# Performance work log

Hardware: AMD Instinct MI355X
Metric: run time of the kernel (lower is better)

Reference implementation:

```python
"""Hybrid interleaved decoder trunk: 4 post-norm (DeepNorm) layers with adaLN conditioning.

Layer i uses token mixer (i mod 2) alone: even layers use DeepSeek-V3-style multi-head latent
attention (low-rank q / kv latents, decoupled shared rotary key, causal softmax); odd layers use
the HGRN2 gated linear recurrence with state expansion (chunkwise form, learned per-layer forget-gate
lower bound that grows with depth, output gate). Every token mixer is followed by a dense SwiGLU FFN.
Each sub-layer: h = x*(1+scale)+shift ; x = LayerNorm(alpha*x + (1+gate)*sublayer(h)),
where (shift, scale, gate) = Linear(silu(c)).

Inputs : x (BATCH, SEQ, D_MODEL) float32, c (BATCH, D_MODEL) float32,
         positions (BATCH, SEQ) int32 absolute token positions (rotary), plus parameters.
Output : (BATCH, SEQ, D_MODEL).
"""
import jax, jax.numpy as jnp
from jax import lax

D_MODEL = 1024
BATCH = 16
SEQ = 2048
DEPTH = 4

N_MIXERS = 2
N_MLA = (DEPTH + 1) // 2
N_HGRN = DEPTH // 2

MLA_HEADS = 16
QK_NOPE = 64
QK_ROPE = 32
V_HEAD = 64
Q_LORA = 768
KV_LORA = 256
ROPE_THETA = 10000.0
Q_BLOCK = 128

HGRN_EXPAND = 128
HGRN_HEADS = D_MODEL // HGRN_EXPAND
HGRN_V = D_MODEL // HGRN_HEADS
HGRN_CHUNK = 64

D_FF = -(-8 * D_MODEL // (3 * 256)) * 256

ALPHA = (2.0 * DEPTH) ** 0.25
BETA = (8.0 * DEPTH) ** -0.25
LN_EPS = 1e-5
RMS_EPS = 1e-6


def layer_norm(x, g, b):
    xf = x.astype(jnp.float32)
    mu = jnp.mean(xf, -1, keepdims=True)
    var = jnp.mean(jnp.square(xf - mu), -1, keepdims=True)
    return ((xf - mu) * lax.rsqrt(var + LN_EPS) * g + b).astype(x.dtype)


def rms_norm(x, g):
    xf = x.astype(jnp.float32)
    ms = jnp.mean(jnp.square(xf), -1, keepdims=True)
    return (xf * lax.rsqrt(ms + RMS_EPS) * g).astype(x.dtype)


def rope_cos_sin(positions):
    inv_freq = ROPE_THETA ** (-jnp.arange(0, QK_ROPE, 2, dtype=jnp.float32) / QK_ROPE)
    ang = positions.astype(jnp.float32)[..., None] * inv_freq
    return jnp.cos(ang), jnp.sin(ang)


def apply_rope(x, cos, sin):
    x1, x2 = jnp.split(x.astype(jnp.float32), 2, axis=-1)
    return jnp.concatenate([x1 * cos - x2 * sin, x1 * sin + x2 * cos], -1).astype(x.dtype)


def causal_mla_attention(q_nope, q_rope, k_nope, k_rope, v):
    S = q_nope.shape[1]
    scale = (QK_NOPE + QK_ROPE) ** -0.5
    neg = jnp.finfo(jnp.float32).min
    outs = []
    for blk in range(S // Q_BLOCK):
        q0 = blk * Q_BLOCK
        kend = q0 + Q_BLOCK
        s = (jnp.einsum('bqhd,bkhd->bhqk', q_nope[:, q0:kend], k_nope[:, :kend])
             + jnp.einsum('bqhr,bkr->bhqk', q_rope[:, q0:kend], k_rope[:, :kend]))
        s = s.astype(jnp.float32) * scale
        mask = (q0 + jnp.arange(Q_BLOCK))[:, None] >= jnp.arange(kend)[None, :]
        p = jax.nn.softmax(jnp.where(mask, s, neg), axis=-1).astype(v.dtype)
        outs.append(jnp.einsum('bhqk,bkhd->bqhd', p, v[:, :kend]))
    return jnp.concatenate(outs, axis=1)


def mla(h, cos, sin, w_in, q_norm_g, w_qb, kv_norm_g, w_kvb, w_o):
    B, S, _ = h.shape
    proj = h @ w_in
    q_lat, kv_lat, k_rope = jnp.split(proj, [Q_LORA, Q_LORA + KV_LORA], axis=-1)
    q = (rms_norm(q_lat, q_norm_g) @ w_qb).reshape(B, S, MLA_HEADS, QK_NOPE + QK_ROPE)
    kv = (rms_norm(kv_lat, kv_norm_g) @ w_kvb).reshape(B, S, MLA_HEADS, QK_NOPE + V_HEAD)
    q_nope, q_rope = jnp.split(q, [QK_NOPE], axis=-1)
    k_nope, v = jnp.split(kv, [QK_NOPE], axis=-1)
    q_rope = apply_rope(q_rope, cos[:, :, None, :], sin[:, :, None, :])
    k_rope = apply_rope(k_rope, cos, sin)
    o = causal_mla_attention(q_nope, q_rope, k_nope, k_rope, v)
    return o.reshape(B, S, MLA_HEADS * V_HEAD) @ w_o


def chunk_gated_recurrence(q, k, v, log_f):
    B, S, H, K = q.shape
    V = v.shape[-1]
    C = HGRN_CHUNK
    N = S // C

    def to_chunks(t):
        return t.reshape(B, N, C, H, t.shape[-1]).transpose(1, 0, 3, 2, 4)

    causal = jnp.tril(jnp.ones((C, C), dtype=bool))[:, :, None]

    def step(state, inp):
        q_c, k_c, v_c, g_c = inp
        b = jnp.cumsum(g_c, axis=-2)
        diff = b[..., :, None, :] - b[..., None, :, :]
        decay = jnp.where(causal, jnp.exp(jnp.where(causal, diff, 0.0)), 0.0)
        attn = jnp.einsum('bhtk,bhsk,bhtsk->bhts', q_c, k_c, decay)
        o = (jnp.einsum('bhts,bhsv->bhtv', attn, v_c)
             + jnp.einsum('bhtk,bhkv->bhtv', q_c * jnp.exp(b), state))
        b_last = b[..., -1:, :]
        state = (jnp.exp(b_last[..., 0, :])[..., None] * state
                 + jnp.einsum('bhsk,bhsv->bhkv', k_c * jnp.exp(b_last - b), v_c))
        return state, o

    state0 = jnp.zeros((B, H, K, V), jnp.float32)
    _, o = lax.scan(step, state0, (to_chunks(q), to_chunks(k), to_chunks(v), to_chunks(log_f)))
    return o.transpose(1, 0, 3, 2, 4).reshape(B, S, H, V)


def hgrn2(h, lb, w_in, g_norm_g, w_o):
    B, S, _ = h.shape
    HK = HGRN_HEADS * HGRN_EXPAND
    HV = HGRN_HEADS * HGRN_V
    q, fx, i, g = jnp.split(h @ w_in, [HK, 2 * HK, 2 * HK + HV], axis=-1)
    q = jax.nn.silu(q.astype(jnp.float32)).reshape(B, S, HGRN_HEADS, HGRN_EXPAND)
    fx = fx.astype(jnp.float32).reshape(B, S, HGRN_HEADS, HGRN_EXPAND)
    lb = lb.astype(jnp.float32).reshape(HGRN_HEADS, HGRN_EXPAND)
    sig = jax.nn.sigmoid(fx)
    f = lb + (1.0 - lb) * sig
    log_f = jnp.log(f)
    k = 1.0 - f
    v = i.astype(jnp.float32).reshape(B, S, HGRN_HEADS, HGRN_V)
    o = chunk_gated_recurrence(q, k, v, log_f)
    o = rms_norm(o, g_norm_g).reshape(B, S, HV).astype(h.dtype)
    return (o * jax.nn.silu(g)) @ w_o


def swiglu(h, w_in, w_out):
    gate, up = jnp.split(h @ w_in, 2, axis=-1)
    return (jax.nn.silu(gate) * up) @ w_out


def ada_mod(c, w, b):
    mod = (jax.nn.silu(c) @ w + b)[:, None, :]
    shift, scale, gate = jnp.split(mod, 3, axis=-1)
    return shift, scale, gate


def _w(k, shape, fan_in, scale=1.0):
    return jax.random.normal(k, shape, jnp.float32) * (scale * fan_in ** -0.5)


def setup_inputs(seed: int = 0) -> dict:
    key = jax.random.key(seed)
    ks = jax.random.split(key, 24)
    D = D_MODEL
    x = jax.random.normal(ks[0], (BATCH, SEQ, D), jnp.float32)
    c = jax.random.normal(ks[1], (BATCH, D), jnp.float32)
    offsets = jax.random.randint(ks[2], (BATCH, 1), 0, 4096, dtype=jnp.int32)
    positions = offsets + jnp.arange(SEQ, dtype=jnp.int32)[None, :]
    mla_w_in = _w(ks[3], (N_MLA, D, Q_LORA + KV_LORA + QK_ROPE), D)
    mla_q_norm = 1.0 + 0.02 * jax.random.normal(ks[4], (N_MLA, Q_LORA), jnp.float32)
    mla_w_qb = _w(ks[5], (N_MLA, Q_LORA, MLA_HEADS * (QK_NOPE + QK_ROPE)), Q_LORA)
    mla_kv_norm = 1.0 + 0.02 * jax.random.normal(ks[6], (N_MLA, KV_LORA), jnp.float32)
    mla_w_kvb = _w(ks[7], (N_MLA, KV_LORA, MLA_HEADS * (QK_NOPE + V_HEAD)), KV_LORA)
    mla_w_o = _w(ks[8], (N_MLA, MLA_HEADS * V_HEAD, D), MLA_HEADS * V_HEAD, BETA)
    hgrn_lb = 0.5 * jax.random.normal(ks[9], (N_HGRN, HGRN_HEADS * HGRN_EXPAND), jnp.float32)
    hgrn_w_in = _w(ks[10], (N_HGRN, D, 2 * HGRN_HEADS * HGRN_EXPAND + HGRN_HEADS * HGRN_V + D), D)
    hgrn_g_norm = 1.0 + 0.02 * jax.random.normal(ks[11], (N_HGRN, HGRN_V), jnp.float32)
    hgrn_w_o = _w(ks[12], (N_HGRN, HGRN_HEADS * HGRN_V, D), HGRN_HEADS * HGRN_V, BETA)
    ffn_w_in = _w(ks[13], (DEPTH, D, 2 * D_FF), D)
    ffn_w_out = _w(ks[14], (DEPTH, D_FF, D), D_FF, BETA)
    ada_w = _w(ks[15], (DEPTH, 2, D, 3 * D), D, 0.1)
    ada_b = 0.01 * jax.random.normal(ks[16], (DEPTH, 2, 3 * D), jnp.float32)
    ln_g = 1.0 + 0.02 * jax.random.normal(ks[17], (DEPTH, 2, D), jnp.float32)
    ln_b = 0.01 * jax.random.normal(ks[18], (DEPTH, 2, D), jnp.float32)
    return {'x': x, 'c': c, 'positions': positions,
            'mla_w_in': mla_w_in, 'mla_q_norm': mla_q_norm, 'mla_w_qb': mla_w_qb,
            'mla_kv_norm': mla_kv_norm, 'mla_w_kvb': mla_w_kvb, 'mla_w_o': mla_w_o,
            'hgrn_lb': hgrn_lb, 'hgrn_w_in': hgrn_w_in, 'hgrn_g_norm': hgrn_g_norm, 'hgrn_w_o': hgrn_w_o,
            'ffn_w_in': ffn_w_in, 'ffn_w_out': ffn_w_out,
            'ada_w': ada_w, 'ada_b': ada_b, 'ln_g': ln_g, 'ln_b': ln_b}


def reference(x, c, positions, mla_w_in, mla_q_norm, mla_w_qb, mla_kv_norm, mla_w_kvb, mla_w_o,
              hgrn_lb, hgrn_w_in, hgrn_g_norm, hgrn_w_o, ffn_w_in, ffn_w_out,
              ada_w, ada_b, ln_g, ln_b):
    cos, sin = rope_cos_sin(positions)
    lb_soft = jax.nn.softmax(hgrn_lb.astype(jnp.float32), axis=0)
    lower_bounds = jnp.cumsum(lb_soft, axis=0) - lb_soft[0]
    for layer in range(DEPTH):
        j = layer // N_MIXERS
        shift, scale, gate = ada_mod(c, ada_w[layer, 0], ada_b[layer, 0])
        h = x * (1.0 + scale) + shift
        if layer % N_MIXERS == 0:
            y = mla(h, cos, sin, mla_w_in[j], mla_q_norm[j], mla_w_qb[j],
                    mla_kv_norm[j], mla_w_kvb[j], mla_w_o[j])
        else:
            y = hgrn2(h, lower_bounds[j], hgrn_w_in[j], hgrn_g_norm[j], hgrn_w_o[j])
        x = layer_norm(ALPHA * x + (1.0 + gate) * y, ln_g[layer, 0], ln_b[layer, 0])
        shift, scale, gate = ada_mod(c, ada_w[layer, 1], ada_b[layer, 1])
        h = x * (1.0 + scale) + shift
        y = swiglu(h, ffn_w_in[layer], ffn_w_out[layer])
        x = layer_norm(ALPHA * x + (1.0 + gate) * y, ln_g[layer, 1], ln_b[layer, 1])
    return x
```

## Files before the change

kernel.hip:

```cpp
#include <hip/hip_runtime.h>
#include <hip/hip_cooperative_groups.h>
#include <cstdio>
#include <cstdint>
#include <cmath>
namespace cg = cooperative_groups;

__device__ __forceinline__ int mk_tid() { int t = (int)threadIdx.x; asm volatile("" : "+v"(t)); return t; }
__device__ __forceinline__ int mk_bid() { int t = (int)blockIdx.x; asm volatile("" : "+s"(t)); return t; }
__device__ __forceinline__ int mk_grid() { int t = (int)gridDim.x; asm volatile("" : "+s"(t)); return t; }
namespace pg8 {
#define PG8_LAS __attribute__((address_space(3)))
typedef unsigned short bf16_t;
typedef short bf16x8 __attribute__((ext_vector_type(8)));
typedef float f32x4 __attribute__((ext_vector_type(4)));
typedef unsigned u32x4 __attribute__((ext_vector_type(4)));
constexpr int BM = 256, BK = 64, HALF = 128, HTB = HALF * BK * 2  , STAGE_BYTES = 8 * HTB, NXCD = 8, WGM = 8;

__host__ __device__ __forceinline__ int lds_byte(int r, int c) { const int st = (r >> 4) * 2 + (c >> 5), rr = r & 15, cc = c & 31, ob = rr * 64 + cc * 2; return st * 1024 + (ob ^ (((ob >> 9) & 1) << 5)); }
__host__ __device__ __forceinline__ void stage_rc(int b, int& R, int& C) { const int st = b / 1024, sb = b % 1024, swz = sb ^ (((sb >> 9) & 1) << 5); R = (st >> 1) * 16 + swz / 64; C = (st & 1) * 32 + (swz % 64) / 2; }
__host__ __device__ __forceinline__ int perm32(int rho) { const int n = rho >> 4, i = rho & 15; return 8 * (i >> 2) + 4 * n + (i & 3); }

struct Unit { int pm, pn; };
struct Gemm { const bf16_t* A; const bf16_t* Bt; int M, N, K; };

// ... 75 lines not shown
            if constexpr (SP2) {
            PG8_LDB(B0, 0, 0); PG8_LDB(B1, 0, 1); PG8_SCHED; PG8_LDA(At, 0, 0); PG8_STAGE(PG8_SA(1, 1), a1 + hstep, voffA);
            PG8_WAIT_V(8); PG8_WAIT_L(0); PG8_BAR; PG8_MMA(0, 0, At, B0); PG8_MMA(0, 1, At, B1); PG8_BAR; PG8_SCHED;
            PG8_LDA(At, 0, 1); PG8_STAGE(PG8_SB(0, 0), b2, voffB); PG8_STAGE(PG8_SB(0, 1), b2 + hstep, voffB); PG8_STAGE(PG8_SA(0, 0), a2, voffA);
            PG8_WAIT_V(8); PG8_WAIT_L(0); PG8_BAR; PG8_MMA(1, 0, At, B0); PG8_MMA(1, 1, At, B1); PG8_BAR; PG8_SCHED;
            PG8_LDB(B0, 1, 0); PG8_LDB(B1, 1, 1); PG8_SCHED; PG8_LDA(At, 1, 0); PG8_STAGE(PG8_SA(0, 1), a2 + hstep, voffA);
            PG8_WAIT_V(8); PG8_WAIT_L(0); PG8_BAR; PG8_MMA(0, 0, At, B0); PG8_MMA(0, 1, At, B1); PG8_BAR; PG8_SCHED;
            PG8_LDA(At, 1, 1); PG8_STAGE(PG8_SB(1, 0), b3, voffB); PG8_STAGE(PG8_SB(1, 1), b3 + hstep, voffB); PG8_STAGE(PG8_SA(1, 0), a3, voffA);
            PG8_WAIT_V(8); PG8_WAIT_L(0); PG8_BAR; PG8_MMA(1, 0, At, B0); PG8_MMA(1, 1, At, B1); PG8_BAR; PG8_SCHED;
            } else {
            PG8_LDB(B0, 0, 0); PG8_SCHED; PG8_LDA(At, 0, 0); PG8_STAGE(PG8_SA(1, 1), a1 + hstep, voffA);
            PG8_WAIT_L(8); PG8_BAR; PG8_WAIT_L(0); PG8_MMA(0, 0, At, B0); PG8_BAR; PG8_SCHED;
            PG8_LDB(B1, 0, 1); PG8_STAGE(PG8_SB(0, 0), b2, voffB);
            PG8_BAR; PG8_WAIT_L(0); PG8_MMA(0, 1, At, B1); PG8_BAR;
            PG8_LDA(At, 0, 1); PG8_STAGE(PG8_SA(0, 0), a2, voffA);
            PG8_BAR; PG8_WAIT_L(0); PG8_MMA(1, 0, At, B0); PG8_BAR; PG8_SCHED;
            PG8_STAGE(PG8_SB(0, 1), b2 + hstep, voffB);
            PG8_WAIT_V(6); PG8_BAR; PG8_MMA(1, 1, At, B1); PG8_BAR;
            PG8_LDB(B0, 1, 0); PG8_SCHED; PG8_LDA(At, 1, 0); PG8_STAGE(PG8_SA(0, 1), a2 + hstep, voffA);
            PG8_WAIT_L(8); PG8_BAR; PG8_WAIT_L(0); PG8_MMA(0, 0, At, B0); PG8_BAR; PG8_SCHED;
            PG8_LDB(B1, 1, 1); PG8_STAGE(PG8_SB(1, 0), b3, voffB);
            PG8_BAR; PG8_WAIT_L(0); PG8_MMA(0, 1, At, B1); PG8_BAR;
            PG8_LDA(At, 1, 1); PG8_STAGE(PG8_SA(1, 0), a3, voffA);
            PG8_BAR; PG8_WAIT_L(0); PG8_MMA(1, 0, At, B0); PG8_BAR; PG8_SCHED;
            PG8_STAGE(PG8_SB(1, 1), b3 + hstep, voffB);
            PG8_WAIT_V(6); PG8_BAR; PG8_MMA(1, 1, At, B1); PG8_BAR;
            }
        }
        if constexpr (ALIGN_EPI) { if (wr == 0) PG8_BAR; }
        if constexpr (!Epi::AFTER_DRAIN) { E(acc, cur, wr, wc, fr, fq); S.done(cur); }
        if (!has_next) break;
#pragma unroll
        for (int a = 0; a < 2; ++a)
#pragma unroll
            for (int b = 0; b < 2; ++b)
#pragma unroll
                for (int m = 0; m < 4; ++m)
#pragma unroll
                    for (int n = 0; n < 2; ++n) acc[a][b][m][n] = (f32x4){0.f, 0.f, 0.f, 0.f};
        cur = nxt; cA = nA; cB = nB; ++ui;
        if constexpr (ALIGN_EPI) { if (wr == 1) PG8_BAR; }
    }
    PG8_WAIT_V(0);
    if constexpr (!ALIGN_EPI) { if (wr == 0) PG8_BAR; }
    PG8_BAR;
    if constexpr (Epi::AFTER_DRAIN) { E.fused(acc, cur, wr, wc, fr, fq, lds, wid, lane); S.done(cur); }
#undef PG8_SA
#undef PG8_SB
#undef PG8_STAGE
#undef PG8_LDA
#undef PG8_LDB
#undef PG8_MMA
#undef PG8_WAIT_V
#undef PG8_WAIT_L
#undef PG8_BAR
#undef PG8_SCHED
}
}

#define LAS __attribute__((address_space(3)))
typedef unsigned short bf16_t;
typedef short bf16x8 __attribute__((ext_vector_type(8)));
typedef short bf16x4 __attribute__((ext_vector_type(4)));
typedef float f32x4 __attribute__((ext_vector_type(4)));
typedef float f32x16 __attribute__((ext_vector_type(16)));
typedef unsigned u32x4 __attribute__((ext_vector_type(4)));
typedef unsigned u32x2 __attribute__((ext_vector_type(2)));

constexpr int M_TOK = 32768, DM = 1024, SEQ = 2048, NB = 16;
constexpr int FF = 2816;
constexpr float ALPHA = 1.681792830507429f;
constexpr float LN_EPS = 1e-5f, RMS_EPS = 1e-6f;
constexpr float QSCALE = 0.10206207261596575f * 1.4426950408889634f;

constexpr size_t MiB = 1u << 20;
constexpr size_t WS_MOD = 0, WS_LB = 3 * MiB / 2, WS_TAB = 2 * MiB;
constexpr size_t W_MWIN = 6 * MiB, W_MWQB = 11 * MiB, W_MWKVB = 31 * MiB / 2, W_MWO = 35 * MiB / 2, W_HWIN = 43 * MiB / 2, W_HWO = 75 * MiB / 2,
                 W_FWIN = 83 * MiB / 2, W_FWOUT = 171 * MiB / 2;
constexpr size_t WS_H = 108 * MiB, WS_R = 172 * MiB;
constexpr size_t R_T = WS_R, R_PROJ = WS_R, R_Q = WS_R, R_LATQ = WS_R + 132 * MiB, R_LATKV = WS_R + 180 * MiB, R_O = WS_R + 132 * MiB,
                 R_KR = WS_R + 196 * MiB, R_KN = WS_R + 198 * MiB, R_VT = WS_R + 262 * MiB;
constexpr size_t R_QS = WS_R, R_LOGF = WS_R + 64 * MiB, R_VV = WS_R + 192 * MiB, R_GS = WS_R + 256 * MiB;
constexpr size_t WS_END = WS_R + 326 * MiB;
constexpr int LDS_BYTES = 131072;

struct Params {
    const float* x; const float* c; const int* pos;
    const float* mla_qn; const float* mla_kvn; const float* hgrn_lb; const float* hgrn_gn;
    const float* ada_w; const float* ada_b; const float* ln_g; const float* ln_b;
    float* X; unsigned char* ws;
    const float* wsrc[8];
    float invf[16];
    int ph_lo, ph_hi;
};
typedef const __attribute__((address_space(4))) Params* ParamsPtr;
struct WType { int K, N, layers, mode; size_t dst; int drows; };
constexpr WType WT[8] = {
    {1024, 1056, 2, 0, W_MWIN, 1280}, {768, 1536, 2, 0, W_MWQB, 1536}, {256, 2048, 2, 2, W_MWKVB, 2048}, {1024, 1024, 2, 0, W_MWO, 1024},
    {1024, 4096, 2, 0, W_HWIN, 4096}, {1024, 1024, 2, 0, W_HWO, 1024}, {1024, 5632, 4, 1, W_FWIN, 5632}, {2816, 1024, 4, 0, W_FWOUT, 1024} };
constexpr int wt_items(int t) { return (WT[t].K / 64) * (WT[t].N / 32); }
constexpr int wt_total() { int s = 0; for (int t = 0; t < 8; ++t) s += wt_items(t) * WT[t].layers; return s; }

__device__ __forceinline__ unsigned pk2(float lo, float hi) { unsigned r; asm volatile("v_cvt_pk_bf16_f32 %0, %1, %2" : "=v"(r) : "v"(lo), "v"(hi)); return r; }
__device__ __forceinline__ float bf2f(unsigned short h) { return __uint_as_float((unsigned)h << 16); }
__device__ __forceinline__ float wave_sum(float v) {
#pragma unroll
    for (int o = 1; o < 64; o <<= 1) v += __shfl_xor(v, o);
    return v;
}
__device__ __forceinline__ float fast_rcp(float x) { return __builtin_amdgcn_rcpf(x); }
__device__ __forceinline__ float sigmoidf_(float x) { return fast_rcp(1.f + __expf(-x)); }
__device__ __forceinline__ float siluf_(float x) { return x * sigmoidf_(x); }
__device__ __forceinline__ int crow(int r, int hi) { return (r & 3) + 8 * (r >> 2) + 4 * hi; }
__device__ __forceinline__ f32x16 mfma32(bf16x8 a, bf16x8 b, f32x16 c) { return __builtin_amdgcn_mfma_f32_32x32x16_bf16(a, b, c, 0, 0, 0); }

struct EpiProj {
    static constexpr bool PERM = false, AFTER_DRAIN = false;
    float* O; int ldc, ncols;
    __device__ __forceinline__ void operator()(const pg8::f32x4 (&acc)[2][2][4][2], const pg8::Unit& u, int wr, int wc, int fr, int fq) const {
        const int row0 = u.pm * 256 + wr * 64 + fr, col0 = u.pn * 256 + wc * 32 + 4 * fq;
#pragma unroll
        for (int ai = 0; ai < 2; ++ai)
#pragma unroll
            for (int m = 0; m < 4; ++m) { float* rp = O + (size_t)(row0 + ai * 128 + m * 16) * ldc;
#pragma unroll
                for (int bj = 0; bj < 2; ++bj)
#pragma unroll
                    for (int n = 0; n < 2; ++n) { const int c = col0 + bj * 128 + n * 16; if (c < ncols) *(f32x4*)(rp + c) = acc[ai][bj][m][n]; } }
    }
};
struct EpiQ {
    static constexpr bool PERM = false, AFTER_DRAIN = false;
    bf16_t* Q; const float* tab;
    __device__ __forceinline__ void operator()(const pg8::f32x4 (&acc)[2][2][4][2], const pg8::Unit& u, int wr, int wc, int fr, int fq) const {
        const int row0 = u.pm * 256 + wr * 64 + fr;
#pragma unroll
        for (int bj = 0; bj < 2; ++bj) {
            const int c0 = u.pn * 256 + bj * 128 + wc * 32; const bool rope = ((c0 >> 5) % 3) == 2;
#pragma unroll
            for (int ai = 0; ai < 2; ++ai)
#pragma unroll
                for (int m = 0; m < 4; ++m) { const int row = row0 + ai * 128 + m * 16;
                    f32x4 v0 = acc[ai][bj][m][0], v1 = acc[ai][bj][m][1];
                    if (rope) { const f32x4 cs = *(const f32x4*)(tab + (size_t)row * 32 + 4 * fq), sn = *(const f32x4*)(tab + (size_t)row * 32 + 16 + 4 * fq);
                        const f32x4 a = v0 * cs - v1 * sn, b = v0 * sn + v1 * cs; v0 = a; v1 = b; }
                    v0 = v0 * QSCALE; v1 = v1 * QSCALE;
                    bf16_t* qp = Q + (size_t)row * 1536 + c0 + 4 * fq;
                    u32x2 w0, w1; w0.x = pk2(v0[0], v0[1]); w0.y = pk2(v0[2], v0[3]); w1.x = pk2(v1[0], v1[1]); w1.y = pk2(v1[2], v1[3]);
                    *(u32x2*)qp = w0; *(u32x2*)(qp + 16) = w1; }
        }
    }
};
struct EpiBf16 {
    static constexpr bool PERM = true, AFTER_DRAIN = false;
    bf16_t* O; int ldc;
    __device__ __forceinline__ void operator()(const pg8::f32x4 (&acc)[2][2][4][2], const pg8::Unit& u, int wr, int wc, int fr, int fq) const {
        const int row0 = u.pm * 256 + wr * 64 + fr, col0 = u.pn * 256 + wc * 32 + 8 * fq;
#pragma unroll
        for (int ai = 0; ai < 2; ++ai)
#pragma unroll
            for (int m = 0; m < 4; ++m) { bf16_t* rp = O + (size_t)(row0 + ai * 128 + m * 16) * ldc + col0;
#pragma unroll
                for (int bj = 0; bj < 2; ++bj) { const f32x4 a0 = acc[ai][bj][m][0], a1 = acc[ai][bj][m][1];
                    u32x4 w; w.x = pk2(a0[0], a0[1]); w.y = pk2(a0[2], a0[3]); w.z = pk2(a1[0], a1[1]); w.w = pk2(a1[2], a1[3]); *(u32x4*)(rp + bj * 128) = w; } }
    }
};
struct EpiVT {
    static constexpr bool PERM = true, AFTER_DRAIN = false;
    bf16_t* VT;
    __device__ __forceinline__ void operator()(const pg8::f32x4 (&acc)[2][2][4][2], const pg8::Unit& u, int wr, int wc, int fr, int fq) const {
        const int row0 = u.pm * 256 + wr * 64 + fr, tok0 = u.pn * 256 + wc * 32 + 8 * fq;
        bf16_t* base = VT + (size_t)(tok0 >> 11) * (1024 * 2048) + (tok0 & 2047);
#pragma unroll
        for (int ai = 0; ai < 2; ++ai)
#pragma unroll
            for (int m = 0; m < 4; ++m) { bf16_t* rp = base + (size_t)(row0 + ai * 128 + m * 16) * 2048;
#pragma unroll
                for (int bj = 0; bj < 2; ++bj) { const f32x4 a0 = acc[ai][bj][m][0], a1 = acc[ai][bj][m][1];
                    u32x4 w; w.x = pk2(a0[0], a0[1]); w.y = pk2(a0[2], a0[3]); w.z = pk2(a1[0], a1[1]); w.w = pk2(a1[2], a1[3]); *(u32x4*)(rp + bj * 128) = w; } }
    }
};
struct EpiResid {
    static constexpr bool PERM = false, AFTER_DRAIN = false;
    float* X; const float* modrow;
    __device__ __forceinline__ void operator()(const pg8::f32x4 (&acc)[2][2][4][2], const pg8::Unit& u, int wr, int wc, int fr, int fq) const {
        const int row0 = u.pm * 256 + wr * 64 + fr, col0 = u.pn * 256 + wc * 32 + 4 * fq;
        const int b = (u.pm * 256) >> 11; const float* gp = modrow + (size_t)b * 3072 + 2048 + col0;
        f32x4 gt[2][2];
#pragma unroll
        for (int bj = 0; bj < 2; ++bj)
#pragma unroll
            for (int n = 0; n < 2; ++n) gt[bj][n] = *(const f32x4*)(gp + bj * 128 + n * 16) + 1.0f;
#pragma unroll
        for (int ai = 0; ai < 2; ++ai)
#pragma unroll
            for (int m = 0; m < 4; ++m) { float* rp = X + (size_t)(row0 + ai * 128 + m * 16) * 1024 + col0;
#pragma unroll
                for (int bj = 0; bj < 2; ++bj)
#pragma unroll
                    for (int n = 0; n < 2; ++n) { f32x4* xp = (f32x4*)(rp + bj * 128 + n * 16); const f32x4 xo = *xp; *xp = xo * ALPHA + gt[bj][n] * acc[ai][bj][m][n]; } }
    }
};
struct EpiSwiGLU {
    static constexpr bool PERM = true, AFTER_DRAIN = false;
    bf16_t* T;
    __device__ __forceinline__ void operator()(const pg8::f32x4 (&acc)[2][2][4][2], const pg8::Unit& u, int wr, int wc, int fr, int fq) const {
        const int row0 = u.pm * 256 + wr * 64 + fr, col0 = u.pn * 128 + wc * 32 + 8 * fq;
#pragma unroll
        for (int ai = 0; ai < 2; ++ai)
#pragma unroll
            for (int m = 0; m < 4; ++m) {
                const f32x4 g0 = acc[ai][0][m][0], g1 = acc[ai][0][m][1], u0 = acc[ai][1][m][0], u1 = acc[ai][1][m][1];
                u32x4 w;
                w.x = pk2(siluf_(g0[0]) * u0[0], siluf_(g0[1]) * u0[1]); w.y = pk2(siluf_(g0[2]) * u0[2], siluf_(g0[3]) * u0[3]);
                w.z = pk2(siluf_(g1[0]) * u1[0], siluf_(g1[1]) * u1[1]); w.w = pk2(siluf_(g1[2]) * u1[2], siluf_(g1[3]) * u1[3]);
                *(u32x4*)(T + (size_t)(row0 + ai * 128 + m * 16) * FF + col0) = w; }
    }
};
struct EpiHgrnIn {
    static constexpr bool PERM = true, AFTER_DRAIN = false;
    bf16_t* QS; float* LOGF; const float* lb;
    __device__ __forceinline__ void operator()(const pg8::f32x4 (&acc)[2][2][4][2], const pg8::Unit& u, int wr, int wc, int fr, int fq) const {
        const int row0 = u.pm * 256 + wr * 64 + fr, region = u.pn >> 2, col0 = (u.pn & 3) * 256 + wc * 32 + 8 * fq;
        if (region == 1) {
#pragma unroll
            for (int bj = 0; bj < 2; ++bj) { const f32x4 l0 = *(const f32x4*)(lb + col0 + bj * 128), l1 = *(const f32x4*)(lb + col0 + bj * 128 + 4);
#pragma unroll
                for (int ai = 0; ai < 2; ++ai)
#pragma unroll
                    for (int m = 0; m < 4; ++m) { float* op = LOGF + (size_t)(row0 + ai * 128 + m * 16) * 1024 + col0 + bj * 128;
                        const f32x4 a0 = acc[ai][bj][m][0], a1 = acc[ai][bj][m][1]; f32x4 r0, r1;
#pragma unroll
                        for (int e = 0; e < 4; ++e) { r0[e] = __logf(l0[e] + (1.f - l0[e]) * sigmoidf_(a0[e])); r1[e] = __logf(l1[e] + (1.f - l1[e]) * sigmoidf_(a1[e])); }
                        *(f32x4*)op = r0; *(f32x4*)(op + 4) = r1; } }
        } else {
            bf16_t* base = QS + (size_t)(region == 0 ? 0 : (region == 2 ? (R_VV - R_QS) / 2 : (R_GS - R_QS) / 2)); const bool act = region != 2;
#pragma unroll
            for (int ai = 0; ai < 2; ++ai)
#pragma unroll
                for (int m = 0; m < 4; ++m)
#pragma unroll
                    for (int bj = 0; bj < 2; ++bj) { f32x4 a0 = acc[ai][bj][m][0], a1 = acc[ai][bj][m][1];
                        if (act) {
#pragma unroll
                            for (int e = 0; e < 4; ++e) { a0[e] = siluf_(a0[e]); a1[e] = siluf_(a1[e]); } }
                        u32x4 w; w.x = pk2(a0[0], a0[1]); w.y = pk2(a0[2], a0[3]); w.z = pk2(a1[0], a1[1]); w.w = pk2(a1[2], a1[3]);
                        *(u32x4*)(base + (size_t)(row0 + ai * 128 + m * 16) * 1024 + col0 + bj * 128) = w; }
        }
    }
};

__device__ __forceinline__ void transpose_item(const float* W, bf16_t* dst, int K, int N, int mode, int item, LAS float* scr, int lane) {
    const int nblk = N / 32, kb = item / nblk, nb = item % nblk, k0 = 64 * kb, n0 = 32 * nb;
    int drow0 = n0;
    if (mode == 1) { const int up = n0 >= FF, j0 = up ? n0 - FF : n0; drow0 = 256 * (j0 >> 7) + (up ? 128 : 0) + (j0 & 127); }
    if (mode == 2) { const int h = n0 >> 7, r = n0 & 127; drow0 = (r < 64) ? h * 64 + r : 1024 + h * 64 + (r - 64); }
#pragma unroll 8
    for (int i = 0; i < 32; ++i) { const int kk = 2 * i + (lane >> 5); scr[kk * 33 + (lane & 31)] = W[(size_t)(k0 + kk) * N + n0 + (lane & 31)]; }
    asm volatile("s_waitcnt lgkmcnt(0)" ::: "memory");
    const int c = lane & 7;
#pragma unroll
    for (int j = 0; j < 4; ++j) { const int n = (lane >> 3) + 8 * j; const LAS float* s = scr + (8 * c) * 33 + n;
        u32x4 o; o.x = pk2(s[0 * 33], s[1 * 33]); o.y = pk2(s[2 * 33], s[3 * 33]); o.z = pk2(s[4 * 33], s[5 * 33]); o.w = pk2(s[6 * 33], s[7 * 33]);
        *(u32x4*)(dst + (size_t)(drow0 + n) * K + k0 + 8 * c) = o; }
    asm volatile("s_waitcnt lgkmcnt(0)" ::: "memory");
}

__device__ __forceinline__ void prologue_phase(ParamsPtr pp, LAS unsigned char* lds) {
    const ParamsPtr p_ = pp;
#define p (*p_)
    const int tid = mk_tid(), lane = tid & 63, wave = __builtin_amdgcn_readfirstlane(tid >> 6);
    const int G = mk_grid();
    {
        LAS float* sc = (LAS float*)lds;
        LAS float* red = (LAS float*)(lds + 65536);
        for (int i = tid; i < NB * DM; i += 512) { const int b = i >> 10, k = i & 1023; const float v = p.c[i]; sc[k * 16 + b] = v / (1.f + __expf(-v)); }
        __syncthreads();
        float* MOD = (float*)(p.ws + WS_MOD);
        for (int it = mk_bid(); it < 8 * 48; it += G) {
            const int ls = it / 48, n0 = (it % 48) * 64, col = tid & 63, kg = tid >> 6;
            const float* W = p.ada_w + (size_t)ls * 1024 * 3072 + (size_t)(kg * 128) * 3072 + n0 + col;
            float acc[16];
#pragma unroll
            for (int b = 0; b < 16; ++b) acc[b] = 0.f;
#pragma unroll 4
            for (int k = 0; k < 128; ++k) { const float w = W[(size_t)k * 3072]; const LAS f32x4* s4 = (const LAS f32x4*)(sc + (kg * 128 + k) * 16);
#pragma unroll
                for (int q = 0; q < 4; ++q) { const f32x4 s = s4[q]; acc[4 * q + 0] += s[0] * w; acc[4 * q + 1] += s[1] * w; acc[4 * q + 2] += s[2] * w; acc[4 * q + 3] += s[3] * w; } }
#pragma unroll
            for (int q = 0; q < 4; ++q) *(LAS f32x4*)(red + (kg * 64 + col) * 16 + 4 * q) = (f32x4){acc[4 * q], acc[4 * q + 1], acc[4 * q + 2], acc[4 * q + 3]};
            __syncthreads();
            { const int b0 = 2 * kg;
#pragma unroll
              for (int bb = 0; bb < 2; ++bb) { float s = 0.f;
#pragma unroll
                  for (int g = 0; g < 8; ++g) s += red[(g * 64 + col) * 16 + b0 + bb];
                  MOD[((size_t)ls * 16 + b0 + bb) * 3072 + n0 + col] = s + p.ada_b[ls * 3072 + n0 + col]; } }
            __syncthreads();
        }
    }
    if (mk_bid() == 0) {
        float* LB = (float*)(p.ws + WS_LB);
        for (int cidx = tid; cidx < 1024; cidx += 512) { const float a0 = p.hgrn_lb[cidx], a1 = p.hgrn_lb[1024 + cidx], mx = fmaxf(a0, a1);
            const float e0 = expf(a0 - mx), e1 = expf(a1 - mx), s0 = e0 / (e0 + e1), s1 = e1 / (e0 + e1);
            LB[cidx] = s0 - s0; LB[1024 + cidx] = (s0 + s1) - s0; }
    }
    {
        float* TAB = (float*)(p.ws + WS_TAB);
        for (int gi = mk_bid() * 512 + tid; gi < M_TOK * 16; gi += G * 512) {
            const int m = gi >> 4, i = gi & 15; const float ang = (float)p.pos[m] * p.invf[i];
            const double r = (double)ang, q = rint(r * 0.63661977236758134308), t = fma(-q, 1.57079632679489661923, r), t2 = t * t;
            const double s = t * (1.0 + t2 * (-1.0 / 6 + t2 * (1.0 / 120 + t2 * (-1.0 / 5040 + t2 * (1.0 / 362880 + t2 * (-1.0 / 39916800 + t2 * (1.0 / 6227020800.0)))))));
            const double c = 1.0 + t2 * (-0.5 + t2 * (1.0 / 24 + t2 * (-1.0 / 720 + t2 * (1.0 / 40320 + t2 * (-1.0 / 3628800 + t2 * (1.0 / 479001600.0))))));
            const int qi = ((int)q) & 3; double cc, ss;
            if (qi == 0) { cc = c; ss = s; } else if (qi == 1) { cc = -s; ss = c; } else if (qi == 2) { cc = -c; ss = -s; } else { cc = s; ss = -c; }
            TAB[(size_t)m * 32 + i] = (float)cc; TAB[(size_t)m * 32 + 16 + i] = (float)ss; }
    }
    {
        for (int gi = mk_bid() * 512 + tid; gi < 2 * 224 * 128; gi += G * 512) { const int l = gi / (224 * 128), r = gi % (224 * 128);
            *(u32x4*)(p.ws + W_MWIN + (size_t)l * 1280 * 1024 * 2 + (size_t)1056 * 1024 * 2 + (size_t)r * 16) = (u32x4){0u, 0u, 0u, 0u}; }
    }
    __syncthreads();
    {
        LAS float* scr = (LAS float*)(lds + wave * 8448);
        const int gw = mk_bid() * 8 + wave, NGW = G * 8;
        for (int it = gw; it < wt_total(); it += NGW) {
            int r = it;
#pragma unroll
            for (int t = 0; t < 8; ++t) {
                const int ni = wt_items(t) * WT[t].layers;
                if (r >= 0 && r < ni) { const int l = r / wt_items(t), item = r % wt_items(t);
                    transpose_item(p.wsrc[t] + (size_t)l * WT[t].K * WT[t].N, (bf16_t*)(p.ws + WT[t].dst) + (size_t)l * WT[t].drows * WT[t].K, WT[t].K, WT[t].N, WT[t].mode, item, scr, lane); }
                r -= ni;
// ... 180 lines not shown
            for (int qd = 0; qd < 4; ++qd) {
                u32x2 w0, w1; w0.x = pk2(st0[4 * qd], st0[4 * qd + 1]); w0.y = pk2(st0[4 * qd + 2], st0[4 * qd + 3]); w1.x = pk2(st1[4 * qd], st1[4 * qd + 1]); w1.y = pk2(st1[4 * qd + 2], st1[4 * qd + 3]);
                *(LAS u32x2*)(lds + SST + (32 * vb + q) * 272 + (32 * (2 * kh) + 8 * qd + 4 * g) * 2) = w0;
                *(LAS u32x2*)(lds + SST + (32 * vb + q) * 272 + (32 * (2 * kh + 1) + 8 * qd + 4 * g) * 2) = w1; }
            __syncthreads();
            if (c + 1 < 64) { const size_t e2 = ebase + (size_t)(c + 1) * 32 * 1024;
#pragma unroll
                for (int i = 0; i < 8; ++i) { lf[i] = LOGF[e2 + (size_t)i * 1024]; qs[i] = QS[e2 + (size_t)i * 1024]; vv[i] = VV[e2 + (size_t)i * 1024]; } }
            const u32x4 gsv = *(const u32x4*)(GS + dbase + (size_t)c * 32 * 1024);
            {
                f32x16 oT;
#pragma unroll
                for (int i = 0; i < 16; ++i) oT[i] = 0.f;
#pragma unroll
                for (int ks = 0; ks < 4; ++ks) { const int k0 = (64 * kh + 16 * ks + 8 * g) * 2;
                    oT = mfma32(*(const LAS bf16x8*)(lds + SST + (32 * vb + q) * 272 + k0), *(const LAS bf16x8*)(lds + QP + q * 272 + k0), oT); }
                if (kh == 0) {
                    f32x16 aT;
#pragma unroll
                    for (int i = 0; i < 16; ++i) aT[i] = 0.f;
#pragma unroll
                    for (int ks = 0; ks < 8; ++ks) { const int k0 = (16 * ks + 8 * g) * 2;
                        aT = mfma32(*(const LAS bf16x8*)(lds + KPN + q * 272 + k0), *(const LAS bf16x8*)(lds + QP + q * 272 + k0), aT); }
#pragma unroll
                    for (int i = 0; i < 16; ++i) { const int s = (i & 3) + 8 * (i >> 2) + 4 * g; if (s > q) aT[i] = 0.f; }
#pragma unroll
                    for (int t2 = 0; t2 < 2; ++t2) {
                        u32x4 pw; pw.x = pk2(aT[8 * t2 + 0], aT[8 * t2 + 1]); pw.y = pk2(aT[8 * t2 + 2], aT[8 * t2 + 3]); pw.z = pk2(aT[8 * t2 + 4], aT[8 * t2 + 5]); pw.w = pk2(aT[8 * t2 + 6], aT[8 * t2 + 7]);
                        const int so = (16 * t2 + 4 * g) * 2;
                        const u32x2 lo = *(const LAS u32x2*)(lds + VTT + (32 * vb + q) * 80 + so), hi = *(const LAS u32x2*)(lds + VTT + (32 * vb + q) * 80 + so + 16);
                        const u32x4 av = (u32x4){lo.x, lo.y, hi.x, hi.y};
                        oT = mfma32(__builtin_bit_cast(bf16x8, av), __builtin_bit_cast(bf16x8, pw), oT); }
                }
#pragma unroll
                for (int qd = 0; qd < 4; ++qd) *(LAS f32x4*)(lds + OPART + kh * 16896 + q * 528 + (32 * vb + 8 * qd + 4 * g) * 4) = (f32x4){oT[4 * qd], oT[4 * qd + 1], oT[4 * qd + 2], oT[4 * qd + 3]};
            }
#pragma unroll
            for (int t2 = 0; t2 < 2; ++t2) { const int so = (16 * t2 + 8 * g) * 2; const bf16x8 bv = *(const LAS bf16x8*)(lds + VTT + (32 * vb + q) * 80 + so);
                st0 = mfma32(*(const LAS bf16x8*)(lds + KPT + (32 * (2 * kh) + q) * 80 + so), bv, st0);
                st1 = mfma32(*(const LAS bf16x8*)(lds + KPT + (32 * (2 * kh + 1) + q) * 80 + so), bv, st1); }
#pragma unroll
            for (int qd = 0; qd < 4; ++qd) { const f32x4 e0 = *(const LAS f32x4*)(lds + ELAST + (32 * (2 * kh) + 8 * qd + 4 * g) * 4), e1 = *(const LAS f32x4*)(lds + ELAST + (32 * (2 * kh + 1) + 8 * qd + 4 * g) * 4);
#pragma unroll
                for (int e = 0; e < 4; ++e) { st0[4 * qd + e] *= e0[e]; st1[4 * qd + e] *= e1[e]; } }
            __syncthreads();
            {
                const LAS float* o0p = (const LAS float*)(lds + OPART + dt * 528 + dpart * 32); const LAS float* o1p = (const LAS float*)(lds + OPART + 16896 + dt * 528 + dpart * 32);
                const f32x4 a0 = *(const LAS f32x4*)o0p + *(const LAS f32x4*)o1p, a1 = *(const LAS f32x4*)(o0p + 4) + *(const LAS f32x4*)(o1p + 4);
                float ss = (a0[0] * a0[0] + a0[1] * a0[1]) + (a0[2] * a0[2] + a0[3] * a0[3]) + (a1[0] * a1[0] + a1[1] * a1[1]) + (a1[2] * a1[2] + a1[3] * a1[3]);
                ss += __shfl_xor(ss, 1); ss += __shfl_xor(ss, 2); ss += __shfl_xor(ss, 4); ss += __shfl_xor(ss, 8);
                const float rstd = 1.0f / sqrtf(ss * (1.f / 128.f) + RMS_EPS);
                const f32x4 r0 = a0 * rstd * gn0, r1 = a1 * rstd * gn1;
                u32x4 w;
                w.x = pk2(r0[0] * bf2f((unsigned short)(gsv.x & 0xffff)), r0[1] * bf2f((unsigned short)(gsv.x >> 16)));
                w.y = pk2(r0[2] * bf2f((unsigned short)(gsv.y & 0xffff)), r0[3] * bf2f((unsigned short)(gsv.y >> 16)));
                w.z = pk2(r1[0] * bf2f((unsigned short)(gsv.z & 0xffff)), r1[1] * bf2f((unsigned short)(gsv.z >> 16)));
                w.w = pk2(r1[2] * bf2f((unsigned short)(gsv.w & 0xffff)), r1[3] * bf2f((unsigned short)(gsv.w >> 16)));
                *(u32x4*)(OG + dbase + (size_t)c * 32 * 1024) = w;
            }
        }
    }
}

constexpr int N_PHASES = 34;
template <class Epi>
__device__ __forceinline__ void run_gemm(LAS unsigned char* lds, const bf16_t* A, const bf16_t* Bt, int N, int K, const Epi& E) {
    asm volatile("" : "+s"(K), "+s"(N));
    pg8::Gemm g{A, Bt, M_TOK, N, K}; pg8::StaticOrder S; S.init(M_TOK, N, mk_grid(), mk_bid());
    pg8::gemm_phase<Epi, pg8::StaticOrder, true, true>((PG8_LAS unsigned char*)lds, g, S, E);
}

template <class Epi>
__device__ __forceinline__ void run_gemm_t(LAS unsigned char* lds, const bf16_t* A, const bf16_t* Bt, int K, const Epi& E) {
    asm volatile("" : "+s"(K));
    pg8::Gemm g{A, Bt, 1024, M_TOK, K}; pg8::StaticOrder S; S.init(1024, M_TOK, mk_grid(), mk_bid());
    pg8::gemm_phase<Epi, pg8::StaticOrder, true, true>((PG8_LAS unsigned char*)lds, g, S, E);
}

__global__ void __launch_bounds__(512, 2) fwd_megakernel(Params p) {
    extern __shared__ __attribute__((aligned(16))) unsigned char lds_raw[];
    LAS unsigned char* lds = (LAS unsigned char*)lds_raw;
    cg::grid_group grid = cg::this_grid();
    const int ph_lo = p.ph_lo, ph_hi = p.ph_hi;
#pragma unroll 1
    for (int ph = ph_lo; ph < ph_hi; ++ph) {
        unsigned long long kptr = (unsigned long long)__builtin_amdgcn_kernarg_segment_ptr(); asm volatile("" : "+s"(kptr));
        const ParamsPtr pp = (ParamsPtr)kptr;
#define p (*pp)
        unsigned char* ws = p.ws;
        float* MOD = (float*)(ws + WS_MOD); const float* TAB = (const float*)(ws + WS_TAB); const float* LB = (const float*)(ws + WS_LB);
        bf16_t* H = (bf16_t*)(ws + WS_H);
        int kind, layer = 0;
        if (ph == 0) kind = 0; else if (ph == 1) kind = 1;
        else { const int qq = ph - 2, pair = qq >> 4, r = qq & 15;
            if (r < 9) { layer = 2 * pair; kind = (r < 6) ? 2 + r : 8 + (r - 6); if (r == 5) kind = 7; }
            else { layer = 2 * pair + 1; const int r2 = r - 9; kind = (r2 == 0) ? 11 : (r2 == 1) ? 12 : (r2 == 2) ? 6 : (r2 == 3) ? 7 : 8 + (r2 - 4); } }
        const int j = layer >> 1;
        switch (kind) {
        case 0: prologue_phase(pp, lds); break;
        case 1: norm_phase(p.x, p.X, false, nullptr, nullptr, true, MOD, H); break;
        case 2: { EpiProj E{(float*)(ws + R_PROJ), 1056, 1056}; run_gemm(lds, H, (const bf16_t*)(ws + W_MWIN) + (size_t)j * 1280 * 1024, 1280, 1024, E); } break;
        case 3: latnorm_phase((const float*)(ws + R_PROJ), p.mla_qn + j * 768, p.mla_kvn + j * 256, TAB, (bf16_t*)(ws + R_LATQ), (bf16_t*)(ws + R_LATKV), (bf16_t*)(ws + R_KR)); break;
        case 4: { EpiQ Eq{(bf16_t*)(ws + R_Q), TAB}; run_gemm(lds, (const bf16_t*)(ws + R_LATQ), (const bf16_t*)(ws + W_MWQB) + (size_t)j * 1536 * 768, 1536, 768, Eq);
                  const bf16_t* Wkv = (const bf16_t*)(ws + W_MWKVB) + (size_t)j * 2048 * 256;
                  EpiBf16 Ek{(bf16_t*)(ws + R_KN), 1024}; run_gemm(lds, (const bf16_t*)(ws + R_LATKV), Wkv, 1024, 256, Ek);
                  EpiVT Ev{(bf16_t*)(ws + R_VT)}; run_gemm_t(lds, Wkv + (size_t)1024 * 256, (const bf16_t*)(ws + R_LATKV), 256, Ev); } break;
        case 5: attn_phase(lds, (const bf16_t*)(ws + R_Q), (const bf16_t*)(ws + R_KN), (const bf16_t*)(ws + R_KR), (const bf16_t*)(ws + R_VT), (bf16_t*)(ws + R_O)); break;
        case 6: { const bool mla = (layer & 1) == 0; EpiResid E{p.X, MOD + (size_t)(2 * layer) * 16 * 3072};
                  const bf16_t* A = mla ? (const bf16_t*)(ws + R_O) : (const bf16_t*)H;
                  const bf16_t* Bt = mla ? (const bf16_t*)(ws + W_MWO) + (size_t)j * 1024 * 1024 : (const bf16_t*)(ws + W_HWO) + (size_t)j * 1024 * 1024;
                  run_gemm(lds, A, Bt, 1024, 1024, E); } break;
        case 7: norm_phase(p.X, p.X, true, p.ln_g + (size_t)(2 * layer) * 1024, p.ln_b + (size_t)(2 * layer) * 1024, true, MOD + (size_t)(2 * layer + 1) * 16 * 3072, H); break;
        case 8: { EpiSwiGLU E{(bf16_t*)(ws + R_T)}; run_gemm(lds, H, (const bf16_t*)(ws + W_FWIN) + (size_t)layer * 5632 * 1024, 5632, 1024, E); } break;
        case 9: { EpiResid E{p.X, MOD + (size_t)(2 * layer + 1) * 16 * 3072}; run_gemm(lds, (const bf16_t*)(ws + R_T), (const bf16_t*)(ws + W_FWOUT) + (size_t)layer * 1024 * FF, 1024, FF, E); } break;
        case 10: norm_phase(p.X, p.X, true, p.ln_g + (size_t)(2 * layer + 1) * 1024, p.ln_b + (size_t)(2 * layer + 1) * 1024, layer < 3, MOD + (size_t)(2 * layer + 2) * 16 * 3072, H); break;
        case 11: { EpiHgrnIn E{(bf16_t*)(ws + R_QS), (float*)(ws + R_LOGF), LB + j * 1024};
                   run_gemm(lds, H, (const bf16_t*)(ws + W_HWIN) + (size_t)j * 4096 * 1024, 4096, 1024, E); } break;
        case 12: hgrn_phase(lds, (const bf16_t*)(ws + R_QS), (const float*)(ws + R_LOGF), (const bf16_t*)(ws + R_VV), (const bf16_t*)(ws + R_GS), p.hgrn_gn + j * 128, H); break;
        default: break;
        }
        if (ph + 1 < ph_hi) grid.sync();
#undef p
    }
}

#ifndef MK_MULTI
#define MK_MULTI 0
#endif
extern "C" void kernel_launch(void* const* d_in, const int* in_sizes, int n_in, void* d_out, int out_size, void* d_ws, size_t ws_size, hipStream_t stream) {
    static int grid = 0;
    if (grid == 0) {
        if (n_in != 19 || out_size != M_TOK * DM || ws_size < WS_END) { fprintf(stderr, "kernel_launch: unexpected sizes: n_in %d out %d ws %zu (need %zu)\n", n_in, out_size, ws_size, (size_t)WS_END); grid = -1; return; }
        int dev = 0, cus = 0, per_cu = 0;
        hipGetDevice(&dev); hipDeviceGetAttribute(&cus, hipDeviceAttributeMultiprocessorCount, dev);
        if (hipFuncSetAttribute((const void*)fwd_megakernel, hipFuncAttributeMaxDynamicSharedMemorySize, LDS_BYTES) != hipSuccess) { fprintf(stderr, "kernel_launch: hipFuncSetAttribute failed\n"); grid = -1; return; }
        hipOccupancyMaxActiveBlocksPerMultiprocessor(&per_cu, (const void*)fwd_megakernel, 512, LDS_BYTES);
        (void)hipGetLastError();
        if (per_cu < 1) per_cu = 1;
        grid = cus * 1;
        fprintf(stderr, "kernel_launch: cus %d per_cu %d grid %d\n", cus, per_cu, grid);
    }
    if (grid < 0) return;
    Params p{};
    p.x = (const float*)d_in[0]; p.c = (const float*)d_in[1]; p.pos = (const int*)d_in[2];
    p.mla_qn = (const float*)d_in[4]; p.mla_kvn = (const float*)d_in[6]; p.hgrn_lb = (const float*)d_in[9]; p.hgrn_gn = (const float*)d_in[11];
    p.ada_w = (const float*)d_in[15]; p.ada_b = (const float*)d_in[16]; p.ln_g = (const float*)d_in[17]; p.ln_b = (const float*)d_in[18];
    p.X = (float*)d_out; p.ws = (unsigned char*)d_ws;
    p.wsrc[0] = (const float*)d_in[3]; p.wsrc[1] = (const float*)d_in[5]; p.wsrc[2] = (const float*)d_in[7]; p.wsrc[3] = (const float*)d_in[8];
    p.wsrc[4] = (const float*)d_in[10]; p.wsrc[5] = (const float*)d_in[12]; p.wsrc[6] = (const float*)d_in[13]; p.wsrc[7] = (const float*)d_in[14];
    for (int i = 0; i < 16; ++i) p.invf[i] = (float)pow(10000.0, -(double)i / 16.0);
#if MK_MULTI
    for (int ph = 0; ph < N_PHASES; ++ph) { p.ph_lo = ph; p.ph_hi = ph + 1; hipLaunchKernelGGL(fwd_megakernel, dim3(grid), dim3(512), LDS_BYTES, stream, p); }
#else
    p.ph_lo = 0; p.ph_hi = N_PHASES;
    void* args[] = {&p};
    hipError_t e = hipLaunchCooperativeKernel((const void*)fwd_megakernel, dim3(grid), dim3(512), args, LDS_BYTES, stream);
    if (e != hipSuccess) fprintf(stderr, "cooperative launch failed: %s (grid %d)\n", hipGetErrorString(e), grid);
#endif
}
```

Baseline: 6.529 ms.

## Replace cooperative grid sync with hierarchical per-XCD atomic barrier

Adds a two-level barrier in global memory. Blocks first count arrivals within their XCD, then one leader per XCD joins a top-level counter, and generation counters release the waiters. The cooperative grid.sync is kept only after the first phase, which discovers per-XCD block counts and caches them in a small extra LDS area. Spin loops carry a timeout escape. The goal is to cut the cost of the many inter-phase grid syncs, at the price of a memset per launch and a custom barrier whose memory ordering must be correct. Probe macros that duplicate phases or syncs are also added but are off by default.

```diff
diff --git a/kernel.hip b/kernel.hip
--- a/kernel.hip
+++ b/kernel.hip
@@ -181,7 +181,8 @@
                  R_KR = WS_R + 196 * MiB, R_KN = WS_R + 198 * MiB, R_VT = WS_R + 262 * MiB;
 constexpr size_t R_QS = WS_R, R_LOGF = WS_R + 64 * MiB, R_VV = WS_R + 192 * MiB, R_GS = WS_R + 256 * MiB;
 constexpr size_t WS_END = WS_R + 326 * MiB;
-constexpr int LDS_BYTES = 131072;
+constexpr int LDS_BYTES = 131072 + 64;
+constexpr size_t WS_BAR = WS_LB + 65536;
 
 struct Params {
     const float* x; const float* c; const int* pos;
@@ -348,6 +349,75 @@
         }
     }
 };
+
+#define XB_TMO      128
+#define XB_XCNT(j)  (256  + 64 * (j))
+#define XB_XSUB(j)  (1280 + 64 * (j))
+#define XB_XGEN(j)  (2304 + 64 * (j))
+#define XB_TOP      3328
+#define XB_TOPGEN   3392
+#define XCD_BAR_WORDS 3456
+#define XB_SPIN_CAP (1u << 18)
+
+__device__ __forceinline__ unsigned xb_ld(unsigned* p)              { return __hip_atomic_load(p, __ATOMIC_RELAXED, __HIP_MEMORY_SCOPE_AGENT); }
+__device__ __forceinline__ unsigned xb_add(unsigned* p, unsigned v) { return __hip_atomic_fetch_add(p, v, __ATOMIC_RELAXED, __HIP_MEMORY_SCOPE_AGENT); }
+__device__ __forceinline__ unsigned xb_xcc_id() { return (unsigned)__builtin_amdgcn_s_getreg((3 << 11) | 20) & 0xFu; }
+#define XB_SPIN(cond, bar) do { unsigned _sp = 0; while (cond) { __builtin_amdgcn_s_sleep(1); \
+    if ((++_sp & 255u) == 0u) { if (xb_ld(&(bar)[XB_TMO])) break; if (_sp > XB_SPIN_CAP) { atomicAdd(&(bar)[XB_TMO], 1u); break; } } } } while (0)
+
+struct XcdBarrier {
+    unsigned* bar; unsigned x;
+    volatile LAS unsigned* st;
+};
+
+__device__ __forceinline__ XcdBarrier xcd_barrier_post(unsigned* bar, volatile LAS unsigned* st) {
+    XcdBarrier b; b.bar = bar; b.x = xb_xcc_id(); b.st = st;
+    if (mk_tid() == 0) (void)xb_add(&bar[XB_XCNT(b.x)], 1u);
+    return b;
+}
+__device__ __forceinline__ void xcd_barrier_complete(unsigned* bar, unsigned x, unsigned& nloc, unsigned& nx) {
+    const unsigned G = (unsigned)mk_grid();
+    unsigned sum, cnt, mine, sp = 0u;
+    for (;;) {
+        sum = 0u; cnt = 0u; mine = 0u;
+#pragma unroll
+        for (unsigned j = 0; j < 16; ++j) { const unsigned c = xb_ld(&bar[XB_XCNT(j)]); sum += c; cnt += (c > 0u) ? 1u : 0u; mine = (j == x) ? c : mine; }
+        if (sum == G) break;
+        __builtin_amdgcn_s_sleep(1);
+        if ((++sp & 255u) == 0u) { if (xb_ld(&bar[XB_TMO])) break; if (sp > XB_SPIN_CAP) { atomicAdd(&bar[XB_TMO], 1u); break; } }
+    }
+    nloc = mine > 0u ? mine : 1u; nx = cnt > 0u ? cnt : 1u;
+}
+
+__device__ __forceinline__ void xcd_barrier(const XcdBarrier& b) {
+    asm volatile("s_waitcnt vmcnt(0)" ::: "memory");
+    __syncthreads();
+    if (mk_tid() == 0) {
+        unsigned* bar = b.bar;
+        __builtin_amdgcn_s_waitcnt(0);
+        unsigned nloc = b.st[0], nx = b.st[1];
+        if (nloc == 0u) { xcd_barrier_complete(bar, b.x, nloc, nx); b.st[0] = nloc; b.st[1] = nx; }
+        const unsigned old = xb_add(&bar[XB_XSUB(b.x)], 1u);
+        const unsigned gen = old / nloc;
+        if (old + 1u == (gen + 1u) * nloc) {
+            __builtin_amdgcn_fence(__ATOMIC_RELEASE, "agent");
+            asm volatile("s_waitcnt vmcnt(0)" ::: "memory");
+            const unsigned og = xb_add(&bar[XB_TOP], 1u);
+            const unsigned tg = og / nx;
+            if (og + 1u == (tg + 1u) * nx) xb_add(&bar[XB_TOPGEN], 1u);
+            else XB_SPIN(xb_ld(&bar[XB_TOPGEN]) == tg, bar);
+            __builtin_amdgcn_fence(__ATOMIC_ACQUIRE, "agent");
+            xb_add(&bar[XB_XGEN(b.x)], 1u);
+            asm volatile("s_waitcnt vmcnt(0)" ::: "memory");
+        } else {
+            XB_SPIN(xb_ld(&bar[XB_XGEN(b.x)]) == gen, bar);
+            __builtin_amdgcn_fence(__ATOMIC_ACQUIRE, "agent");
+            asm volatile("s_waitcnt vmcnt(0)" ::: "memory");
+        }
+    }
+    __syncthreads();
+}
+
 
 __device__ __forceinline__ void transpose_item(const float* W, bf16_t* dst, int K, int N, int mode, int item, LAS float* scr, int lane) {
     const int nblk = N / 32, kb = item / nblk, nb = item % nblk, k0 = 64 * kb, n0 = 32 * nb;
@@ -694,6 +764,9 @@
     LAS unsigned char* lds = (LAS unsigned char*)lds_raw;
     cg::grid_group grid = cg::this_grid();
     const int ph_lo = p.ph_lo, ph_hi = p.ph_hi;
+    if (mk_tid() < 16) ((volatile LAS unsigned*)(lds + 131072))[mk_tid()] = 0u;
+    __syncthreads();
+    const XcdBarrier bar = xcd_barrier_post((unsigned*)(p.ws + WS_BAR), (volatile LAS unsigned*)(lds + 131072));
 #pragma unroll 1
     for (int ph = ph_lo; ph < ph_hi; ++ph) {
         unsigned long long kptr = (unsigned long long)__builtin_amdgcn_kernarg_segment_ptr(); asm volatile("" : "+s"(kptr));
@@ -717,7 +790,11 @@
                   const bf16_t* Wkv = (const bf16_t*)(ws + W_MWKVB) + (size_t)j * 2048 * 256;
                   EpiBf16 Ek{(bf16_t*)(ws + R_KN), 1024}; run_gemm(lds, (const bf16_t*)(ws + R_LATKV), Wkv, 1024, 256, Ek);
                   EpiVT Ev{(bf16_t*)(ws + R_VT)}; run_gemm_t(lds, Wkv + (size_t)1024 * 256, (const bf16_t*)(ws + R_LATKV), 256, Ev); } break;
-        case 5: attn_phase(lds, (const bf16_t*)(ws + R_Q), (const bf16_t*)(ws + R_KN), (const bf16_t*)(ws + R_KR), (const bf16_t*)(ws + R_VT), (bf16_t*)(ws + R_O)); break;
+        case 5:
+#if defined(PROBE_DUP_ATTN)
+            attn_phase(lds, (const bf16_t*)(ws + R_Q), (const bf16_t*)(ws + R_KN), (const bf16_t*)(ws + R_KR), (const bf16_t*)(ws + R_VT), (bf16_t*)(ws + R_O));
+#endif
+            attn_phase(lds, (const bf16_t*)(ws + R_Q), (const bf16_t*)(ws + R_KN), (const bf16_t*)(ws + R_KR), (const bf16_t*)(ws + R_VT), (bf16_t*)(ws + R_O)); break;
         case 6: { const bool mla = (layer & 1) == 0; EpiResid E{p.X, MOD + (size_t)(2 * layer) * 16 * 3072};
                   const bf16_t* A = mla ? (const bf16_t*)(ws + R_O) : (const bf16_t*)H;
                   const bf16_t* Bt = mla ? (const bf16_t*)(ws + W_MWO) + (size_t)j * 1024 * 1024 : (const bf16_t*)(ws + W_HWO) + (size_t)j * 1024 * 1024;
@@ -728,10 +805,17 @@
         case 10: norm_phase(p.X, p.X, true, p.ln_g + (size_t)(2 * layer + 1) * 1024, p.ln_b + (size_t)(2 * layer + 1) * 1024, layer < 3, MOD + (size_t)(2 * layer + 2) * 16 * 3072, H); break;
         case 11: { EpiHgrnIn E{(bf16_t*)(ws + R_QS), (float*)(ws + R_LOGF), LB + j * 1024};
                    run_gemm(lds, H, (const bf16_t*)(ws + W_HWIN) + (size_t)j * 4096 * 1024, 4096, 1024, E); } break;
-        case 12: hgrn_phase(lds, (const bf16_t*)(ws + R_QS), (const float*)(ws + R_LOGF), (const bf16_t*)(ws + R_VV), (const bf16_t*)(ws + R_GS), p.hgrn_gn + j * 128, H); break;
+        case 12:
+#if defined(PROBE_DUP_REC)
+            hgrn_phase(lds, (const bf16_t*)(ws + R_QS), (const float*)(ws + R_LOGF), (const bf16_t*)(ws + R_VV), (const bf16_t*)(ws + R_GS), p.hgrn_gn + j * 128, H);
+#endif
+            hgrn_phase(lds, (const bf16_t*)(ws + R_QS), (const float*)(ws + R_LOGF), (const bf16_t*)(ws + R_VV), (const bf16_t*)(ws + R_GS), p.hgrn_gn + j * 128, H); break;
         default: break;
         }
-        if (ph + 1 < ph_hi) grid.sync();
+        if (ph + 1 < ph_hi) { if (ph == ph_lo) grid.sync(); else xcd_barrier(bar); }
+#if defined(PROBE_DUP_SYNC)
+        if (ph + 1 < ph_hi) { xcd_barrier(bar); xcd_barrier(bar); xcd_barrier(bar); xcd_barrier(bar); }
+#endif
 #undef p
     }
 }
@@ -753,6 +837,7 @@
         fprintf(stderr, "kernel_launch: cus %d per_cu %d grid %d\n", cus, per_cu, grid);
     }
     if (grid < 0) return;
+    if (hipMemsetAsync((char*)d_ws + WS_BAR, 0, XCD_BAR_WORDS * 4, stream) != hipSuccess) { fprintf(stderr, "kernel_launch: memset failed\n"); return; }
     Params p{};
     p.x = (const float*)d_in[0]; p.c = (const float*)d_in[1]; p.pos = (const int*)d_in[2];
     p.mla_qn = (const float*)d_in[4]; p.mla_kvn = (const float*)d_in[6]; p.hgrn_lb = (const float*)d_in[9]; p.hgrn_gn = (const float*)d_in[11];
```

After: 6.003 ms. -8.0%, faster.
